# Kernel tuning notes

Hardware: AMD Instinct MI355X
Metric: run time of the kernel (lower is better)

The kernel has to match this reference:

```python
import math
import jax, jax.numpy as jnp
from jax import lax
import numpy as np

D_MODEL = 2048
BATCH = 8
SEQ = 2048
DEPTH = 4
DEC_BATCH = 32
DEC_SEQ = 64
PAST_LEN = 1024

CHUNK = 64
D_MIX = D_MODEL
A_HEADS = 4
A_HEAD_DIM = 128
A_WIDTH = A_HEADS * A_HEAD_DIM
IDX_HEADS = 16
IDX_DIM = 64
DSA_TOPK = 256
B_HEADS = 4
B_HEAD_DIM = 128
B_WIDTH = B_HEADS * B_HEAD_DIM
B_PREV_CHUNKS = 8
B_WIN = B_PREV_CHUNKS * CHUNK
REL_CLIP = 128
C_WIDTH = D_MIX - A_WIDTH - B_WIDTH
C_HEAD_DIM = 64
C_HEADS = C_WIDTH // C_HEAD_DIM
C_GROUPS = 4
C_STATE = 128
CONV_W = 4
CONV_DIM = C_WIDTH + 2 * C_GROUPS * C_STATE
D_FF = 4 * D_MODEL
ROPE_THETA = 500000.0
EPS = 1e-5

_COLS = (A_WIDTH, A_WIDTH, A_WIDTH, IDX_HEADS * IDX_DIM, IDX_DIM, IDX_HEADS,
         B_WIDTH, B_WIDTH, B_WIDTH,
         C_WIDTH, CONV_DIM, C_HEADS)
SPLIT_OFFSETS = tuple(int(v) for v in np.cumsum(_COLS)[:-1])
IN_COLS = int(sum(_COLS))


def rms_norm(x, w):
    x32 = x.astype(jnp.float32)
    y = x32 * lax.rsqrt(jnp.mean(x32 * x32, axis=-1, keepdims=True) + EPS)
    return y.astype(x.dtype) * w


def partial_rope(x, pos):
    d = x.shape[-1]
    rot = d // 4
    half = rot // 2
    inv = ROPE_THETA ** (-jnp.arange(half, dtype=jnp.float32) * 2.0 / rot)
    ang = pos.astype(jnp.float32)[:, None] * inv[None, :]
    cos = jnp.cos(ang)[None, :, None, :]
    sin = jnp.sin(ang)[None, :, None, :]
    x32 = x.astype(jnp.float32)
    x1, x2 = x32[..., :half], x32[..., half:rot]
    out = jnp.concatenate([x1 * cos - x2 * sin, x2 * cos + x1 * sin, x32[..., rot:]], axis=-1)
    return out.astype(x.dtype)


def dsa_select_attend(q, qi, wi, k, v, ki, limit, topk):
    S = k.shape[1]
    d = q.shape[-1]
    idx_logits = jnp.einsum('bqhd,bsd->bqhs', qi, ki).astype(jnp.float32) * IDX_DIM ** -0.5
    score = jnp.einsum('bqhs,bqh->bqs', jax.nn.relu(idx_logits), wi.astype(jnp.float32))
    admissible = jnp.arange(S) < limit
    score = jnp.where(admissible[None, None, :], score, -jnp.inf)
    _, sel = lax.top_k(score, topk)
    valid = sel < limit
    kg = jax.vmap(lambda kk, ii: kk[ii])(k, sel)
    vg = jax.vmap(lambda vv, ii: vv[ii])(v, sel)
    logits = jnp.einsum('bqhd,bqkhd->bhqk', q, kg).astype(jnp.float32) * d ** -0.5
    logits = jnp.where(valid[:, None, :, :], logits, -jnp.inf)
    p = jax.nn.softmax(logits, axis=-1).astype(v.dtype)
    return jnp.einsum('bhqk,bqkhd->bqhd', p, vg)


def dsa_prompt(q, qi, wi, k, v, ki):
    b, t = q.shape[:2]
    nc = t // CHUNK
    topk = min(DSA_TOPK, t // 4)

    def one_chunk(c):
        s0 = c * CHUNK
        sl = lambda a: lax.dynamic_slice_in_dim(a, s0, CHUNK, axis=1)
        return dsa_select_attend(sl(q), sl(qi), sl(wi), k, v, ki, s0 + CHUNK, topk)

    o = lax.map(one_chunk, jnp.arange(nc))
    return jnp.moveaxis(o, 0, 1).reshape(b, t, A_HEADS, A_HEAD_DIM)


def dsa_sample(q, qi, wi, k, v, ki):
    L = k.shape[1]
    topk = min(DSA_TOPK, L // 4)

    def one_seq(a):
        return dsa_select_attend(*[z[None] for z in a], L, topk)[0]

    return lax.map(one_seq, (q, qi, wi, k, v, ki))


def rel_bias(table, rel):
    return table[:, jnp.clip(rel, -REL_CLIP, REL_CLIP) + REL_CLIP]


def band_attn_prompt(q, k, v, table):
    b, t, h, d = q.shape
    nc = t // CHUNK
    nb = B_PREV_CHUNKS + 1
    qc = q.reshape(b, nc, CHUNK, h, d)
    pad = ((0, 0), (B_WIN, 0), (0, 0), (0, 0))
    kc = jnp.pad(k, pad).reshape(b, nc + B_PREV_CHUNKS, CHUNK, h, d)
    vc = jnp.pad(v, pad).reshape(b, nc + B_PREV_CHUNKS, CHUNK, h, d)
    band_idx = jnp.arange(nc)[:, None] + jnp.arange(nb)[None, :]
    kb = kc[:, band_idx].reshape(b, nc, nb * CHUNK, h, d)
    vb = vc[:, band_idx].reshape(b, nc, nb * CHUNK, h, d)
    j = jnp.arange(nb * CHUNK)
    rel = (B_WIN + jnp.arange(CHUNK))[:, None] - j[None, :]
    valid = (jnp.arange(nc)[:, None] * CHUNK - B_WIN + j[None, :]) >= 0
    logits = jnp.einsum('bcqhd,bckhd->bchqk', qc, kb).astype(jnp.float32) * d ** -0.5
    logits = logits + rel_bias(table, rel).astype(jnp.float32)[None, None]
    logits = jnp.where(valid[None, :, None, None, :], logits, -jnp.inf)
    p = jax.nn.softmax(logits, axis=-1).astype(v.dtype)
    o = jnp.einsum('bchqk,bckhd->bcqhd', p, vb)
    return o.reshape(b, t, h, d)


def band_attn_sample(q, k_new, v_new, k_buf, v_buf, table):
    t = q.shape[1]
    d = q.shape[-1]
    nbuf = k_buf.shape[1]
    k = jnp.concatenate([k_buf, k_new], axis=1)
    v = jnp.concatenate([v_buf, v_new], axis=1)
    rel = (nbuf + jnp.arange(t))[:, None] - jnp.arange(nbuf + t)[None, :]
    logits = jnp.einsum('bqhd,bkhd->bhqk', q, k).astype(jnp.float32) * d ** -0.5
    logits = logits + rel_bias(table, rel).astype(jnp.float32)[None]
    p = jax.nn.softmax(logits, axis=-1).astype(v.dtype)
    return jnp.einsum('bhqk,bkhd->bqhd', p, v)


def causal_dwconv(x, buf, w, bias):
    t = x.shape[1]
    xp = jnp.concatenate([buf, x], axis=1)
    y = bias + xp[:, 0:t] * w[0]
    for j in range(1, CONV_W):
        y = y + xp[:, j:j + t] * w[j]
    return y, xp[:, -(CONV_W - 1):]


def segsum(a):
    T = a.shape[-1]
    cs = jnp.cumsum(a, axis=-1)
    seg = cs[..., :, None] - cs[..., None, :]
    mask = jnp.tril(jnp.ones((T, T), dtype=bool))
    return jnp.where(mask, seg, -jnp.inf)


def ssd_scan(x, dt, a, bm, cm, h0, block):
    b, L, H, P = x.shape
    nc = L // block
    xd = (x * dt[..., None]).reshape(b, nc, block, H, P)
    ad = (dt * a).reshape(b, nc, block, H).transpose(0, 3, 1, 2)
    bm = bm.reshape(b, nc, block, H, -1)
    cm = cm.reshape(b, nc, block, H, -1)
    a_cs = jnp.cumsum(ad, axis=-1)
    decay_in = jnp.exp(segsum(ad))
    cb = jnp.einsum('bclhn,bcshn->bhcls', cm, bm)
    y_diag = jnp.einsum('bhcls,bcshp->bclhp', cb * decay_in, xd)
    decay_to_end = jnp.exp(a_cs[..., -1:] - a_cs)
    chunk_states = jnp.einsum('bclhn,bhcl,bclhp->bchpn', bm, decay_to_end, xd)
    states = jnp.concatenate([h0[:, None], chunk_states], axis=1)
    chunk_decay = jnp.exp(segsum(jnp.pad(a_cs[..., -1], ((0, 0), (0, 0), (1, 0)))))
    states = jnp.einsum('bhzc,bchpn->bzhpn', chunk_decay, states)
    h_in, h_last = states[:, :-1], states[:, -1]
    y_off = jnp.einsum('bclhn,bchpn,bhcl->bclhp', cm, h_in, jnp.exp(a_cs))
    return (y_diag + y_off).reshape(b, L, H, P), h_last


def ssd_mixer(z, xbc, dt_raw, conv_buf, h0, conv_w, conv_b, dt_bias, a_log, d_skip, gate_norm, block):
    f32 = jnp.float32
    b, t = z.shape[:2]
    xbc_c, new_buf = causal_dwconv(xbc, conv_buf, conv_w, conv_b)
    xbc_c = jax.nn.silu(xbc_c)
    xs, bs, cs = jnp.split(xbc_c, [C_WIDTH, C_WIDTH + C_GROUPS * C_STATE], axis=-1)
    rep = C_HEADS // C_GROUPS
    xs = xs.reshape(b, t, C_HEADS, C_HEAD_DIM).astype(f32)
    bs = jnp.repeat(bs.reshape(b, t, C_GROUPS, C_STATE).astype(f32), rep, axis=2)
    cs = jnp.repeat(cs.reshape(b, t, C_GROUPS, C_STATE).astype(f32), rep, axis=2)
    dt = jax.nn.softplus(dt_raw.astype(f32) + dt_bias.astype(f32))
    a = -jnp.exp(a_log.astype(f32))
    y, h_last = ssd_scan(xs, dt, a, bs, cs, h0.astype(f32), block)
    y = (y + d_skip.astype(f32)[:, None] * xs).reshape(b, t, C_WIDTH)
    g = (y * jax.nn.silu(z.astype(f32))).reshape(b, t, C_GROUPS, C_WIDTH // C_GROUPS)
    g = g * lax.rsqrt(jnp.mean(g * g, axis=-1, keepdims=True) + EPS)
    out = g.reshape(b, t, C_WIDTH).astype(z.dtype) * gate_norm
    return out, h_last.astype(z.dtype), new_buf


def trunk_layer(x, pos, lw, past):
    (norm1, w_in, w_out, b_rel, conv_w, conv_b, dt_bias, a_log, d_skip, gate_norm,
     norm2, w_up, w_down) = lw
    b, t, _ = x.shape
    h = rms_norm(x, norm1)
    proj = jnp.einsum('btd,de->bte', h, w_in)
    aq, ak, av, iq, ik, iw, bq, bk, bv, cz, cxbc, cdt = jnp.split(proj, SPLIT_OFFSETS, axis=-1)
    aq = partial_rope(aq.reshape(b, t, A_HEADS, A_HEAD_DIM), pos)
    ak = partial_rope(ak.reshape(b, t, A_HEADS, A_HEAD_DIM), pos)
    av = av.reshape(b, t, A_HEADS, A_HEAD_DIM)
    iq = partial_rope(iq.reshape(b, t, IDX_HEADS, IDX_DIM), pos)
    ik = partial_rope(ik.reshape(b, t, 1, IDX_DIM), pos)[:, :, 0]
    iw = iw * IDX_HEADS ** -0.5
    bq = bq.reshape(b, t, B_HEADS, B_HEAD_DIM)
    bk = bk.reshape(b, t, B_HEADS, B_HEAD_DIM)
    bv = bv.reshape(b, t, B_HEADS, B_HEAD_DIM)
    if past is None:
        o_a = dsa_prompt(aq, iq, iw, ak, av, ik)
        o_b = band_attn_prompt(bq, bk, bv, b_rel)
        conv_buf = jnp.zeros((b, CONV_W - 1, CONV_DIM), x.dtype)
        h0 = jnp.zeros((b, C_HEADS, C_HEAD_DIM, C_STATE), jnp.float32)
        block = CHUNK
        nkeep = min(B_WIN, t)
        b_k_rows, b_v_rows = bk[:, t - nkeep:], bv[:, t - nkeep:]
    else:
        pk, pv, pki, pbk, pbv, ph, pconv = past
        o_a = dsa_sample(aq, iq, iw,
                         jnp.concatenate([pk, ak], axis=1),
                         jnp.concatenate([pv, av], axis=1),
                         jnp.concatenate([pki, ik], axis=1))
        o_b = band_attn_sample(bq, bk, bv, pbk, pbv, b_rel)
        conv_buf, h0, block = pconv, ph, t
        b_k_rows, b_v_rows = bk, bv
    o_c, h_last, conv_new = ssd_mixer(cz, cxbc, cdt, conv_buf, h0, conv_w, conv_b,
                                      dt_bias, a_log, d_skip, gate_norm, block)
    mix = jnp.concatenate([o_a.reshape(b, t, A_WIDTH), o_b.reshape(b, t, B_WIDTH), o_c], axis=-1)
    x = x + jnp.einsum('bte,ed->btd', mix, w_out)
    u = jax.nn.relu(jnp.einsum('btd,df->btf', rms_norm(x, norm2), w_up))
    x = x + jnp.einsum('btf,fd->btd', jnp.square(u), w_down)
    return x, (ak, av, ik, b_k_rows, b_v_rows, h_last, conv_new)


def stack_states(states):
    return [jnp.stack([s[i] for s in states], axis=0) for i in range(7)]


def setup_inputs(seed: int = 0) -> dict:
    key = jax.random.key(seed)
    ks = jax.random.split(key, 24)
    f32 = jnp.float32
# ... rest of the reference not shown
```

## Files before the change

### kernel.hip

```cpp
#include <hip/hip_runtime.h>
#include <cstdio>
#include <cstdint>
#include <cstddef>
namespace pg8 {
#define PG8_LAS __attribute__((address_space(3)))
typedef unsigned short bf16_t;
typedef short bf16x8 __attribute__((ext_vector_type(8)));
typedef float f32x4 __attribute__((ext_vector_type(4)));
typedef unsigned u32x4 __attribute__((ext_vector_type(4)));
constexpr int BM = 256, BK = 64, HALF = 128, HTB = HALF * BK * 2  , STAGE_BYTES = 8 * HTB, NXCD = 8, WGM = 8;

__host__ __device__ __forceinline__ int lds_byte(int r, int c) { const int st = (r >> 4) * 2 + (c >> 5), rr = r & 15, cc = c & 31, ob = rr * 64 + cc * 2; return st * 1024 + (ob ^ (((ob >> 9) & 1) << 5)); }
__host__ __device__ __forceinline__ void stage_rc(int b, int& R, int& C) { const int st = b / 1024, sb = b % 1024, swz = sb ^ (((sb >> 9) & 1) << 5); R = (st >> 1) * 16 + swz / 64; C = (st & 1) * 32 + (swz % 64) / 2; }
__host__ __device__ __forceinline__ int perm32(int rho) { const int n = rho >> 4, i = rho & 15; return 8 * (i >> 2) + 4 * n + (i & 3); }

struct Unit { int pm, pn; };
struct Gemm { const bf16_t* A; const bf16_t* Bt; int M, N, K; };

struct StaticOrder {
    int nM, nN, nwg, G, c;
    __host__ __device__ void init(int M, int N, int G_, int c_) { nM = M / BM; nN = N / BM; nwg = nM * nN; G = G_; c = c_; }
    __host__ __device__ bool next(int i, Unit& u) const {
        const long L = (long)i * G + c; if (L >= nwg) return false;
        int wgid = (int)L; { const int q = nwg / NXCD, r = nwg % NXCD, xcd = wgid % NXCD, off = wgid / NXCD; wgid = (xcd < r ? xcd * (q + 1) : r * (q + 1) + (xcd - r) * q) + off; }
// ... 366 lines not shown
}
DI void sincos_tab(float ang, float& c, float& s) {
    const double a = (double)ang; const double kq = rint(a * 0.63661977236758134308); const double x = a - kq * 1.57079632679489661923; const double x2 = x * x;
    const double sn = x * (1.0 + x2 * (-1.0 / 6 + x2 * (1.0 / 120 + x2 * (-1.0 / 5040 + x2 * (1.0 / 362880 + x2 * (-1.0 / 39916800 + x2 * (1.0 / 6227020800.0)))))));
    const double cn = 1.0 + x2 * (-0.5 + x2 * (1.0 / 24 + x2 * (-1.0 / 720 + x2 * (1.0 / 40320 + x2 * (-1.0 / 3628800 + x2 * (1.0 / 479001600 + x2 * (-1.0 / 87178291200.0)))))));
    const int q = ((int)kq) & 3;
    const double cc = (q == 0) ? cn : (q == 1) ? -sn : (q == 2) ? -cn : sn;
    const double sc = (q == 0) ? sn : (q == 1) ? cn : (q == 2) ? -sn : -cn;
    c = (float)cc; s = (float)sc;
}
DI void p0_prologue(const Ctx& C, const Args& A) {
    LAS float* scr = (LAS float*)(C.lds + C.wave * 16384);
    const int gw = C.bid * NWAVES + C.wave, NGW = C.G * NWAVES;
    constexpr int I_IN = (DM / 64) * (INC / 32), I_OUT = (DM / 64) * (DM / 32), I_UP = (DM / 64) * (DFF / 32), I_DN = (DFF / 64) * (DM / 32), I_L = I_IN + I_OUT + I_UP + I_DN;
    for (int it = gw; it < DEPTH * I_L; it += NGW) {
        const int l = it / I_L; int r = it % I_L;
        if (r < I_IN) { p0_transpose_item(A.in[10] + (size_t)l * DM * INC, DM, INC, w_in_t(C, l), scr, r, C.lane); continue; } r -= I_IN;
        if (r < I_OUT) { p0_transpose_item(A.in[11] + (size_t)l * DM * DM, DM, DM, w_out_t(C, l), scr, r, C.lane); continue; } r -= I_OUT;
        if (r < I_UP) { p0_transpose_item(A.in[20] + (size_t)l * DM * DFF, DM, DFF, w_up_t(C, l), scr, r, C.lane); continue; } r -= I_UP;
        p0_transpose_item(A.in[21] + (size_t)l * DFF * DM, DFF, DM, w_dn_t(C, l), scr, r, C.lane);
    }
    { const int gt = C.bid * NTHR + C.tid, NGT = C.G * NTHR; constexpr int CH_L = (INP - INC) * DM / 8;
      for (int i = gt; i < DEPTH * CH_L; i += NGT) { const int l = i / CH_L, c = i % CH_L; ((u32x4*)(w_in_t(C, l) + (size_t)INC * DM))[c] = (u32x4){0u, 0u, 0u, 0u}; }
      float* ra = ws_f(C, WS_ROPE); float* ri = ra + 2048 * 16 * 2;
      for (int i = gt; i < 2048 * 24; i += NGT) { const int pos = i / 24, k = i % 24; const bool isa = k < 16; const int fi = isa ? k : k - 16;
          const double ex = isa ? (double)fi / 16.0 : (double)fi / 8.0; const float inv = (float)exp2(-ex * 18.931568569324174  );
          const float ang = (float)pos * inv; float c, s; sincos_tab(ang, c, s);
          float* dst = isa ? ra + (pos * 16 + fi) * 2 : ri + (pos * 8 + fi) * 2; dst[0] = c; dst[1] = s; } }
    for (int m = gw; m < NTOK; m += NGW) { const float* src = m < NTP ? A.in[0] + (size_t)m * DM : A.in[1] + (size_t)(m - NTP) * DM;
        rms_row(src, ws_f(C, WS_X) + (size_t)m * DM, A.in[9], ws_bf(C, WS_H) + (size_t)m * DM, nullptr, C.lane); }
}

DI void cvt_store8(const bf16* src, float* dst) {
    const u32x4 v = *(const u32x4*)src; float f[8]; unpack8(v, f);
    ((f32x4*)dst)[0] = (f32x4){f[0], f[1], f[2], f[3]}; ((f32x4*)dst)[1] = (f32x4){f[4], f[5], f[6], f[7]};
}
DI void m0_row(const Ctx& C, const Args& A, int l, int r, int lane) {
    bf16* P = ws_bf(C, WS_PU) + (size_t)r * INP;
    const bool smp = r >= NTP; int b, t, pos;
    if (!smp) { b = r >> 11; t = r & 2047; pos = t; } else { const int rr = r - NTP; b = rr >> 6; t = rr & 63; pos = PAST + t; }
    float* out = C.out;
    float* o_ak = smp ? out + OFF_S_AK + ((size_t)(l * DBAT + b) * DSEQ + t) * 512 : out + OFF_P_AK + ((size_t)(l * NB + b) * SEQ + t) * 512;
    float* o_av = smp ? out + OFF_S_AV + ((size_t)(l * DBAT + b) * DSEQ + t) * 512 : out + OFF_P_AV + ((size_t)(l * NB + b) * SEQ + t) * 512;
    float* o_ki = smp ? out + OFF_S_KI + ((size_t)(l * DBAT + b) * DSEQ + t) * 64 : out + OFF_P_KI + ((size_t)(l * NB + b) * SEQ + t) * 64;
    const float* ropeA = ws_f(C, WS_ROPE) + (size_t)pos * 32; const float* ropeI = ws_f(C, WS_ROPE) + 2048 * 32 + (size_t)pos * 16;
    {
        const int i = lane & 15, c1 = (lane >> 4) * 128 + i, c2 = c1 + 16; const float cs = ropeA[2 * i], sn = ropeA[2 * i + 1];
        float x1 = bf2f(P[C_AQ + c1]), x2 = bf2f(P[C_AQ + c2]);
        P[C_AQ + c1] = f2bf(x1 * cs - x2 * sn); P[C_AQ + c2] = f2bf(x2 * cs + x1 * sn);
        x1 = bf2f(P[C_AK + c1]); x2 = bf2f(P[C_AK + c2]);
        const float y1 = x1 * cs - x2 * sn, y2 = x2 * cs + x1 * sn;
        P[C_AK + c1] = f2bf(y1); P[C_AK + c2] = f2bf(y2); o_ak[c1] = y1; o_ak[c2] = y2;
    }
    if (lane < 48) { const int col = (lane / 12) * 128 + 32 + (lane % 12) * 8; cvt_store8(P + C_AK + col, o_ak + col); }
    cvt_store8(P + C_AV + lane * 8, o_av + lane * 8);
#pragma unroll
    for (int k = 0; k < 2; ++k) {
        const int pid = lane + 64 * k, i = pid & 7, c1 = C_IQ + (pid >> 3) * 64 + i, c2 = c1 + 8; const float cs = ropeI[2 * i], sn = ropeI[2 * i + 1];
        const float x1 = bf2f(P[c1]), x2 = bf2f(P[c2]);
        P[c1] = f2bf(x1 * cs - x2 * sn); P[c2] = f2bf(x2 * cs + x1 * sn);
    }
    if (lane < 8) { const int i = lane; const float cs = ropeI[2 * i], sn = ropeI[2 * i + 1];
        const float x1 = bf2f(P[C_IK + i]), x2 = bf2f(P[C_IK + i + 8]); const float y1 = x1 * cs - x2 * sn, y2 = x2 * cs + x1 * sn;
        P[C_IK + i] = f2bf(y1); P[C_IK + i + 8] = f2bf(y2); o_ki[i] = y1; o_ki[i + 8] = y2;
    } else if (lane < 14) { const int col = 16 + (lane - 8) * 8; cvt_store8(P + C_IK + col, o_ki + col); }
    const bool keep = smp || t >= SEQ - BWIN;
    if (keep) {
        const size_t ro = smp ? ((size_t)(l * DBAT + b) * DSEQ + t) * 512 : ((size_t)(l * NB + b) * BWIN + (t - (SEQ - BWIN))) * 512;
        float* o_bk = out + (smp ? OFF_S_BK : OFF_P_BK) + ro; float* o_bv = out + (smp ? OFF_S_BV : OFF_P_BV) + ro;
        cvt_store8(P + C_BK + lane * 8, o_bk + lane * 8); cvt_store8(P + C_BV + lane * 8, o_bv + lane * 8);
    }
    if (lane < 16) { const float x = bf2f(P[C_DT + lane]) + A.in[15][l * 16 + lane];
        const float sp = x > 20.f ? x : log1pf(__expf(x)); ws_f(C, WS_DTS)[(size_t)r * 16 + lane] = sp; }
    const float* cw = A.in[13] + (size_t)l * 4 * 2048; const float* cb = A.in[14] + (size_t)l * 2048;
    const float* sconv = A.in[8] + (size_t)(l * DBAT + b) * 3 * 2048;
    bf16* xo = ws_bf(C, WS_XBC) + (size_t)r * 2048;
    const int stt = smp ? DSEQ - 3 : SEQ - 3;
    float* o_conv = (t >= stt) ? (smp ? out + OFF_S_CONV + ((size_t)(l * DBAT + b) * 3 + (t - stt)) * 2048 : out + OFF_P_CONV + ((size_t)(l * NB + b) * 3 + (t - stt)) * 2048) : nullptr;
#pragma unroll 1
    for (int it = 0; it < 4; ++it) {
        const int ch = (lane + 64 * it) * 8;
        float acc[8], x[8];
        { const f32x4 b0 = *(const f32x4*)(cb + ch), b1 = *(const f32x4*)(cb + ch + 4); acc[0] = b0.x; acc[1] = b0.y; acc[2] = b0.z; acc[3] = b0.w; acc[4] = b1.x; acc[5] = b1.y; acc[6] = b1.z; acc[7] = b1.w; }
#pragma unroll
        for (int j = 0; j < 4; ++j) {
            const int tt = t - 3 + j; bool have = true;
            if (tt >= 0) { unpack8(*(const u32x4*)(P + (ptrdiff_t)(j - 3) * INP + C_XBC + ch), x); }
            else if (smp) { const float* sp = sconv + (size_t)(3 + tt) * 2048 + ch; const f32x4 s0 = *(const f32x4*)sp, s1 = *(const f32x4*)(sp + 4);
                x[0] = s0.x; x[1] = s0.y; x[2] = s0.z; x[3] = s0.w; x[4] = s1.x; x[5] = s1.y; x[6] = s1.z; x[7] = s1.w; }
            else have = false;
            if (have) { const f32x4 w0 = *(const f32x4*)(cw + j * 2048 + ch), w1 = *(const f32x4*)(cw + j * 2048 + ch + 4);
                acc[0] += x[0] * w0.x; acc[1] += x[1] * w0.y; acc[2] += x[2] * w0.z; acc[3] += x[3] * w0.w; acc[4] += x[4] * w1.x; acc[5] += x[5] * w1.y; acc[6] += x[6] * w1.z; acc[7] += x[7] * w1.w; }
        }
        if (o_conv) { ((f32x4*)(o_conv + ch))[0] = (f32x4){x[0], x[1], x[2], x[3]}; ((f32x4*)(o_conv + ch))[1] = (f32x4){x[4], x[5], x[6], x[7]}; }
#pragma unroll
        for (int k = 0; k < 8; ++k) acc[k] = acc[k] / (1.f + __expf(-acc[k]));
        *(u32x4*)(xo + ch) = pack8(acc);
    }
}
DI void cvt_chunks(const float* src, bf16* dst, size_t nchunk, size_t gt, size_t ngt) {
    for (size_t i = gt; i < nchunk; i += ngt) { const f32x4 a = ((const f32x4*)src)[2 * i], b = ((const f32x4*)src)[2 * i + 1];
        u32x4 o; o.x = pk2(a.x, a.y); o.y = pk2(a.z, a.w); o.z = pk2(b.x, b.y); o.w = pk2(b.z, b.w); ((u32x4*)dst)[i] = o; }
}
DI void m0_phase(const Ctx& C, const Args& A, int l) {
    const int gw = C.bid * NWAVES + C.wave, NGW = C.G * NWAVES;
    for (int r = gw; r < NTOK; r += NGW) m0_row(C, A, l, r, C.lane);
    const size_t gt = (size_t)C.bid * NTHR + C.tid, ngt = (size_t)C.G * NTHR;
    cvt_chunks(A.in[2] + (size_t)l * DBAT * PAST * 512, ws_bf(C, WS_CAK), (size_t)DBAT * PAST * 512 / 8, gt, ngt);
    cvt_chunks(A.in[3] + (size_t)l * DBAT * PAST * 512, ws_bf(C, WS_CAV), (size_t)DBAT * PAST * 512 / 8, gt, ngt);
    cvt_chunks(A.in[4] + (size_t)l * DBAT * PAST * 64, ws_bf(C, WS_CKI), (size_t)DBAT * PAST * 64 / 8, gt, ngt);
    cvt_chunks(A.in[5] + (size_t)l * DBAT * BWIN * 512, ws_bf(C, WS_CBK), (size_t)DBAT * BWIN * 512 / 8, gt, ngt);
    cvt_chunks(A.in[6] + (size_t)l * DBAT * BWIN * 512, ws_bf(C, WS_CBV), (size_t)DBAT * BWIN * 512 / 8, gt, ngt);
}

struct KVSrc { const bf16* k0; const bf16* v0; int s0; int n0; const bf16* k1; const bf16* v1; int s1; };
template <int MODE>
DI void attn_unit(const Ctx& C, const bf16* Qp, int qstride, const KVSrc& S, int tile_lo, int tile_hi, bf16* Op, int ostride) {
    int tid = C.tid, lane = C.lane; asm volatile("" : "+v"(tid), "+v"(lane));
    const int w = C.wave, r = lane & 31, hh = lane >> 5;
    const int head = w >> 1, q = (w & 1) * 32 + r;
    LAS unsigned char* Vs = C.lds + ATT_V;
    bf16x8 qf[8];
    { const bf16* qrow = Qp + (size_t)q * qstride + head * 128 + 8 * hh;
#pragma unroll
      for (int ks = 0; ks < 8; ++ks) qf[ks] = *(const bf16x8*)(qrow + 16 * ks); }
    f32x16 o[4];
#pragma unroll
    for (int d = 0; d < 4; ++d)
#pragma unroll
        for (int i = 0; i < 16; ++i) o[d][i] = 0.f;
    float m = -1e30f, lsum = 0.f;
    constexpr float SC2 = 0.08838834764831845f * 1.4426950408889634f;
    constexpr float L2E = 1.4426950408889634f;
    bf16x8 kf[8]; u32x4 vr[4];
#define ATT_KLOAD(tile_) do { const int key_ = (tile_) * 32 + r; const bf16* kp_ = (key_ < S.n0 ? S.k0 + (ptrdiff_t)key_ * S.s0 : S.k1 + (ptrdiff_t)(key_ - S.n0) * S.s1) + head * 128 + 8 * hh; \
        _Pragma("unroll") for (int ks_ = 0; ks_ < 8; ++ks_) kf[ks_] = *(const bf16x8*)(kp_ + 16 * ks_); } while (0)
#define ATT_VLOAD(tile_) do { _Pragma("unroll") for (int i_ = 0; i_ < 4; ++i_) { const int ci_ = tid + 512 * i_, row_ = ci_ >> 6, ch_ = ci_ & 63, key_ = (tile_) * 32 + row_; \
        const bf16* vp_ = key_ < S.n0 ? S.v0 + (ptrdiff_t)key_ * S.s0 : S.v1 + (ptrdiff_t)(key_ - S.n0) * S.s1; vr[i_] = *(const u32x4*)(vp_ + ch_ * 8); } } while (0)
#define ATT_VSTORE(buf_) do { _Pragma("unroll") for (int i_ = 0; i_ < 4; ++i_) { const int ci_ = tid + 512 * i_, row_ = ci_ >> 6, ch_ = ci_ & 63; \
        *(LAS u32x4*)(Vs + (buf_) * (32 * VSTR) + row_ * VSTR + ch_ * 16) = vr[i_]; } } while (0)
    ATT_KLOAD(tile_lo); ATT_VLOAD(tile_lo);
    __syncthreads();
    ATT_VSTORE(0);
    if (tile_lo + 1 < tile_hi) ATT_VLOAD(tile_lo + 1);
    __syncthreads();
    const int i16 = lane & 15;
    LAS unsigned char* vbase = Vs + (4 * hh + (i16 >> 2)) * VSTR + (head * 128 + 16 * ((lane >> 4) & 1) + 4 * (i16 & 3)) * 2;
    const LAS float* btab = (const LAS float*)(C.lds + ATT_SEL) + head * 257;
    const LAS unsigned* sel = (const LAS unsigned*)(C.lds + ATT_SEL) + q * 64;
#pragma unroll 1
    for (int tile = tile_lo; tile < tile_hi; ++tile) {
        const int cur = (tile - tile_lo) & 1;
        f32x16 s;
#pragma unroll
        for (int i = 0; i < 16; ++i) s[i] = 0.f;
#pragma unroll
        for (int ks = 0; ks < 8; ++ks) s = mfma32(kf[ks], qf[ks], s);
        if (tile + 1 < tile_hi) ATT_KLOAD(tile + 1);
        if (MODE == 0) {
            const unsigned wd = sel[tile] >> (4 * hh);
#pragma unroll
            for (int i = 0; i < 16; ++i) s[i] = ((wd >> ((i & 3) + 8 * (i >> 2))) & 1u) ? s[i] * SC2 : -INFINITY;
        } else {
            if (tile <= 11) { const float bb = btab[256] * L2E;
#pragma unroll
                for (int i = 0; i < 16; ++i) s[i] = s[i] * SC2 + bb;
            } else {
#pragma unroll
                for (int i = 0; i < 16; ++i) { int rel = BWIN + q - (tile * 32 + crow(i, hh)); rel = rel > 128 ? 128 : rel; s[i] = s[i] * SC2 + btab[rel + 128] * L2E; }
            }
        }
        float mx = s[0];
#pragma unroll
        for (int i = 1; i < 16; ++i) mx = fmaxf(mx, s[i]);
        mx = fmaxf(mx, __shfl_xor(mx, 32));
        const float mn = fmaxf(m, mx), alpha = __builtin_amdgcn_exp2f(m - mn);
        float rs = 0.f;
#pragma unroll
        for (int i = 0; i < 16; ++i) { s[i] = __builtin_amdgcn_exp2f(s[i] - mn); rs += s[i]; }
        rs += __shfl_xor(rs, 32);
        lsum = lsum * alpha + rs; m = mn;
#pragma unroll
        for (int d = 0; d < 4; ++d)
#pragma unroll
            for (int i = 0; i < 16; ++i) o[d][i] *= alpha;
        bf16x8 pf[2];
#pragma unroll
        for (int s2 = 0; s2 < 2; ++s2) { u32x4 pk; pk.x = pk2(s[8 * s2], s[8 * s2 + 1]); pk.y = pk2(s[8 * s2 + 2], s[8 * s2 + 3]); pk.z = pk2(s[8 * s2 + 4], s[8 * s2 + 5]); pk.w = pk2(s[8 * s2 + 6], s[8 * s2 + 7]);
            pf[s2] = __builtin_bit_cast(bf16x8, pk); }
        LAS unsigned char* vb = vbase + cur * (32 * VSTR);
#pragma unroll
        for (int d = 0; d < 4; ++d)
#pragma unroll
            for (int s2 = 0; s2 < 2; ++s2) {
                const s16x4 lo = tr_read(vb + (16 * s2) * VSTR + d * 64), hi = tr_read(vb + (16 * s2 + 8) * VSTR + d * 64);
                const bf16x8 vt = __builtin_shufflevector(lo, hi, 0, 1, 2, 3, 4, 5, 6, 7);
                o[d] = mfma32(vt, pf[s2], o[d]);
            }
        if (tile + 1 < tile_hi) { ATT_VSTORE(cur ^ 1); if (tile + 2 < tile_hi) ATT_VLOAD(tile + 2); }
        __syncthreads();
    }
#undef ATT_KLOAD
#undef ATT_VLOAD
#undef ATT_VSTORE
    const float inv = 1.0f / lsum;
    bf16* orow = Op + (size_t)q * ostride + head * 128 + 4 * hh;
#pragma unroll
    for (int d = 0; d < 4; ++d)
#pragma unroll
        for (int g = 0; g < 4; ++g) { u32x2 p; p.x = pk2(o[d][4 * g] * inv, o[d][4 * g + 1] * inv); p.y = pk2(o[d][4 * g + 2] * inv, o[d][4 * g + 3] * inv);
            *(u32x2*)(orow + 32 * d + 8 * g) = p; }
}

DI unsigned fkey(float f) { const unsigned u = __float_as_uint(f); return (u & 0x80000000u) ? ~u : (u | 0x80000000u); }
DI void dsa_unit(const Ctx& C, int l, int u) {
    int lane = C.lane; asm volatile("" : "+v"(lane));
    const int w = C.wave, r = lane & 31, hh = lane >> 5;
    const bf16* PROJ = ws_bf(C, WS_PU);
    int qrow0, NT, limit; KVSrc S; const bf16* ik0; const bf16* ik1; int iks0, ikn0;
    if (u < 256) { const int c = 31 - (u >> 3), b = u & 7; qrow0 = b * SEQ + c * 64; NT = 2 * (c + 1); limit = 64 * (c + 1);
        const bf16* base = PROJ + (size_t)(b * SEQ) * INP;
        S.k0 = base + C_AK; S.v0 = base + C_AV; S.s0 = INP; S.n0 = limit; S.k1 = S.k0; S.v1 = S.v0; S.s1 = INP;
        ik0 = base + C_IK; iks0 = INP; ikn0 = limit; ik1 = ik0;
    } else { const int b = u - 256; qrow0 = NTP + b * DSEQ; NT = (PAST + DSEQ) / 32; limit = PAST + DSEQ;
        const bf16* nb = PROJ + (size_t)qrow0 * INP;
        S.k0 = ws_bf(C, WS_CAK) + (size_t)b * PAST * 512; S.v0 = ws_bf(C, WS_CAV) + (size_t)b * PAST * 512; S.s0 = 512; S.n0 = PAST; S.k1 = nb + C_AK; S.v1 = nb + C_AV; S.s1 = INP;
        ik0 = ws_bf(C, WS_CKI) + (size_t)b * PAST * 64; iks0 = 64; ikn0 = PAST; ik1 = nb + C_IK;
    }
    float* SC = ws_f(C, WS_SC) + (size_t)C.bid * 64 * 2048;
    LAS unsigned* SEL = (LAS unsigned*)(C.lds + ATT_SEL);
#pragma unroll 1
    for (int pass = 0; pass < 2; ++pass) {
        bf16x8 af[2][4]; float wt[2][16];
#pragma unroll
        for (int np = 0; np < 2; ++np) { const int pp = pass * 2 + np;
            const bf16* ap = PROJ + (size_t)(qrow0 + 8 * w + 2 * pp + (r >> 4)) * INP + C_IQ + (r & 15) * 64 + 8 * hh;
#pragma unroll
            for (int ks = 0; ks < 4; ++ks) af[np][ks] = *(const bf16x8*)(ap + 16 * ks);
#pragma unroll
            for (int i = 0; i < 16; ++i) { const int qi = 8 * w + 2 * pp + (i >> 3), hd = (i & 3) + 8 * ((i >> 2) & 1) + 4 * hh;
                wt[np][i] = bf2f(PROJ[(size_t)(qrow0 + qi) * INP + C_IW + hd]) * (0.25f * 0.125f); } }
        bf16x8 bk[4], bn[4];
#define IDX_LOAD(dst_, tile_) do { const int key_ = (tile_) * 32 + r; const bf16* kp_ = (key_ < ikn0 ? ik0 + (size_t)key_ * iks0 : ik1 + (size_t)(key_ - ikn0) * INP) + 8 * hh; \
            _Pragma("unroll") for (int ks_ = 0; ks_ < 4; ++ks_) dst_[ks_] = *(const bf16x8*)(kp_ + 16 * ks_); } while (0)
        IDX_LOAD(bn, 0);
#pragma unroll 1
        for (int tile = 0; tile < NT; ++tile) {
#pragma unroll
            for (int ks = 0; ks < 4; ++ks) bk[ks] = bn[ks];
            if (tile + 1 < NT) IDX_LOAD(bn, tile + 1);
#pragma unroll
            for (int np = 0; np < 2; ++np) {
                f32x16 acc;
#pragma unroll
                for (int i = 0; i < 16; ++i) acc[i] = 0.f;
#pragma unroll
                for (int ks = 0; ks < 4; ++ks) acc = mfma32(af[np][ks], bk[ks], acc);
                float p0 = 0.f, p1 = 0.f;
#pragma unroll
                for (int i = 0; i < 8; ++i) { p0 += fmaxf(acc[i], 0.f) * wt[np][i]; p1 += fmaxf(acc[8 + i], 0.f) * wt[np][8 + i]; }
                const float t0 = p0 + __shfl_xor(p0, 32), t1 = p1 + __shfl_xor(p1, 32);
                const int ql = 8 * w + 2 * (pass * 2 + np) + hh;
                SC[(size_t)ql * 2048 + tile * 32 + r] = hh ? t1 : t0;
            }
        }
    }
#undef IDX_LOAD
    asm volatile("s_waitcnt vmcnt(0)" ::: "memory");
#pragma unroll 1
    for (int pp = 0; pp < 4; ++pp) {
        const int ql = 8 * w + 2 * pp + hh;
        unsigned v[64];
#pragma unroll
        for (int i = 0; i < 64; ++i) { const float f = (i < NT) ? __hip_atomic_load(SC + (size_t)ql * 2048 + i * 32 + r, __ATOMIC_RELAXED, __HIP_MEMORY_SCOPE_AGENT) : -INFINITY; v[i] = fkey(f); }
        unsigned T = 0u;
        if (limit > 256) {
#pragma unroll 1
            for (int bit = 31; bit >= 8; --bit) {
                const unsigned cand = T | (1u << bit); int c0 = 0, c1 = 0;
#pragma unroll
                for (int i = 0; i < 64; ++i) { const unsigned long long mk = __ballot(v[i] >= cand); c0 += __popc((unsigned)mk); c1 += __popc((unsigned)(mk >> 32)); }
                if ((hh ? c1 : c0) >= 256) T = cand;
            }
        }
#pragma unroll
        for (int i = 0; i < 64; ++i) { unsigned long long mk = __ballot(v[i] >= T); if (i >= NT) mk = 0ull;
            if (lane == 0) { SEL[(8 * w + 2 * pp) * 64 + i] = (unsigned)mk; SEL[(8 * w + 2 * pp + 1) * 64 + i] = (unsigned)(mk >> 32); } }
    }
    __syncthreads();
    attn_unit<0>(C, PROJ + (size_t)qrow0 * INP + C_AQ, INP, S, 0, NT, ws_bf(C, WS_MIX) + (size_t)qrow0 * DM, DM);
}

DI void band_unit(const Ctx& C, const Args& A, int l, int u) {
    const bf16* PROJ = ws_bf(C, WS_PU);
    int qrow0, tlo; KVSrc S;
    if (u < 256) { const int c = 31 - (u >> 3), b = u & 7; qrow0 = b * SEQ + c * 64; tlo = c < 8 ? (8 - c) * 2 : 0;
        const bf16* base = PROJ + ((ptrdiff_t)b * SEQ + c * 64 - BWIN) * INP;
        S.k0 = base + C_BK; S.v0 = base + C_BV; S.s0 = INP; S.n0 = BWIN + 64; S.k1 = S.k0; S.v1 = S.v0; S.s1 = INP;
    } else { const int b = u - 256; qrow0 = NTP + b * DSEQ; tlo = 0;
        const bf16* nb = PROJ + (size_t)qrow0 * INP;
        S.k0 = ws_bf(C, WS_CBK) + (size_t)b * BWIN * 512; S.v0 = ws_bf(C, WS_CBV) + (size_t)b * BWIN * 512; S.s0 = 512; S.n0 = BWIN; S.k1 = nb + C_BK; S.v1 = nb + C_BV; S.s1 = INP;
    }
    LAS float* bt = (LAS float*)(C.lds + ATT_SEL);
    const float* brel = A.in[12] + (size_t)l * 4 * 257;
    for (int i = C.tid; i < 4 * 257; i += NTHR) bt[i] = brel[i];
    __syncthreads();
    attn_unit<1>(C, PROJ + (size_t)qrow0 * INP + C_BQ, INP, S, tlo, (BWIN + 64) / 32, ws_bf(C, WS_MIX) + (size_t)qrow0 * DM + 512, DM);
}

DI void ssd_unit(const Ctx& C, const Args& A, int l, int row0, int nchunks, int h, const float* h0, float* hout) {
    int tid = C.tid, lane = C.lane; asm volatile("" : "+v"(tid), "+v"(lane));
    const int w = C.wave, r = lane & 31, hh = lane >> 5, g = h >> 2;
    LAS unsigned char* L = C.lds;
    LAS unsigned char* Cs = L + SSD_CS; LAS unsigned char* Bs = L + SSD_BS; LAS unsigned char* XD = L + SSD_XD; LAS unsigned char* XDW = L + SSD_XDW; LAS unsigned char* Ms = L + SSD_MS; LAS unsigned char* Ys = L + SSD_Y;
    LAS float* v_acs = (LAS float*)(L + SSD_VEC); LAS float* v_e = v_acs + 64;
    const bf16* XBC = ws_bf(C, WS_XBC); const bf16* PROJ = ws_bf(C, WS_PU); const float* DTS = ws_f(C, WS_DTS); float* G = ws_f(C, WS_G);
    const float a_h = -expf(A.in[16][l * 16 + h]); const float dsk = A.in[17][l * 16 + h];
    const int erow = tid >> 3, ech = tid & 7;
    f32x16 Hacc[2];
#pragma unroll
    for (int pb = 0; pb < 2; ++pb)
#pragma unroll
        for (int i = 0; i < 16; ++i) Hacc[pb][i] = 0.f;
    u32x4 pC[2], pB[2], pX, pZ; float pDt;
#define SSD_LOAD(c_) do { const int rb_ = row0 + (c_) * 64; \
        _Pragma("unroll") for (int i_ = 0; i_ < 2; ++i_) { const int ci_ = tid + 512 * i_; const bf16* src_ = XBC + (size_t)(rb_ + (ci_ >> 4)) * 2048 + g * 128 + (ci_ & 15) * 8; pB[i_] = *(const u32x4*)(src_ + 1024); pC[i_] = *(const u32x4*)(src_ + 1536); } \
        pX = *(const u32x4*)(XBC + (size_t)(rb_ + erow) * 2048 + h * 64 + ech * 8); pZ = *(const u32x4*)(PROJ + (size_t)(rb_ + erow) * INP + C_CZ + h * 64 + ech * 8); \
        pDt = DTS[(size_t)(rb_ + lane) * 16 + h]; } while (0)
    SSD_LOAD(0);
    __syncthreads();
    if (w >= 4) { const int nb = w - 4;
#pragma unroll
        for (int pb = 0; pb < 2; ++pb)
#pragma unroll
            for (int i = 0; i < 16; ++i) { const int p = 32 * pb + crow(i, hh), n = 32 * nb + r; const float v = h0 ? h0[p * 128 + n] : 0.f; Hacc[pb][i] = v;
                *(LAS bf16*)(L + SSD_HS + p * HSTR + n * 2) = f2bf(v); } }
#pragma unroll 1
    for (int c = 0; c < nchunks; ++c) {
        const int rbase = row0 + c * 64;
        LAS unsigned char* Hcur = L + SSD_HS + (c & 1) * 64 * HSTR; LAS unsigned char* Hnxt = L + SSD_HS + ((c + 1) & 1) * 64 * HSTR;
        const float dtl = pDt; float acs = dtl * a_h;
#pragma unroll
        for (int o = 1; o < 64; o <<= 1) { const float t = __shfl_up(acs, o); if (lane >= o) acs += t; }
        const float Atot = __shfl(acs, 63);
        const float wl = __expf(Atot - acs);
        if (w == 0) { v_acs[lane] = acs; v_e[lane] = __expf(acs); }
#pragma unroll
        for (int i = 0; i < 2; ++i) { const int ci = tid + 512 * i, row = ci >> 4, ch = ci & 15; *(LAS u32x4*)(Bs + row * CSTR + ch * 16) = pB[i]; *(LAS u32x4*)(Cs + row * CSTR + ch * 16) = pC[i]; }
        float xraw[8]; unpack8(pX, xraw); const u32x4 zc = pZ;
        { float xd[8], xw[8]; const float dt = __shfl(dtl, erow & 63), wv = __shfl(wl, erow & 63);
#pragma unroll
          for (int k = 0; k < 8; ++k) { xd[k] = xraw[k] * dt; xw[k] = xd[k] * wv; }
          *(LAS u32x4*)(XD + erow * XSTR + ech * 16) = pack8(xd); *(LAS u32x4*)(XDW + erow * XSTR + ech * 16) = pack8(xw); }
        if (c + 1 < nchunks) SSD_LOAD(c + 1);
        __syncthreads();
        if (w < 4) {
            const int lb = w >> 1, sb = w & 1; f32x16 acc;
#pragma unroll
            for (int i = 0; i < 16; ++i) acc[i] = 0.f;
            if (sb <= lb) {
#pragma unroll
                for (int ks = 0; ks < 8; ++ks) { const bf16x8 a = *(const LAS bf16x8*)(Cs + (32 * lb + r) * CSTR + (16 * ks + 8 * hh) * 2), b = *(const LAS bf16x8*)(Bs + (32 * sb + r) * CSTR + (16 * ks + 8 * hh) * 2);
                    acc = mfma32(a, b, acc); } }
            const int s = 32 * sb + r; const float acs_s = v_acs[s];
#pragma unroll
            for (int i = 0; i < 16; ++i) { const int lr = 32 * lb + crow(i, hh); const float v = (s <= lr) ? acc[i] * __expf(v_acs[lr] - acs_s) : 0.f; *(LAS bf16*)(Ms + lr * MSTR + s * 2) = f2bf(v); }
        } else {
            const int nb = w - 4; const float dec = __expf(Atot);
#pragma unroll
            for (int pb = 0; pb < 2; ++pb) {
#pragma unroll
                for (int i = 0; i < 16; ++i) Hacc[pb][i] *= dec;
#pragma unroll
                for (int ks = 0; ks < 4; ++ks) { const bf16x8 a = trfrag(XDW, XSTR, 16 * ks, 32 * pb, lane), b = trfrag(Bs, CSTR, 16 * ks, 32 * nb, lane); Hacc[pb] = mfma32(a, b, Hacc[pb]); }
#pragma unroll
                for (int i = 0; i < 16; ++i) *(LAS bf16*)(Hnxt + (32 * pb + crow(i, hh)) * HSTR + (32 * nb + r) * 2) = f2bf(Hacc[pb][i]);
            }
        }
        __syncthreads();
        if (w < 4) {
            const int lb = w >> 1, pb = w & 1; f32x16 yd, yo;
#pragma unroll
            for (int i = 0; i < 16; ++i) { yd[i] = 0.f; yo[i] = 0.f; }
#pragma unroll
            for (int ks = 0; ks < 4; ++ks) { const bf16x8 a = *(const LAS bf16x8*)(Ms + (32 * lb + r) * MSTR + (16 * ks + 8 * hh) * 2), b = trfrag(XD, XSTR, 16 * ks, 32 * pb, lane); yd = mfma32(a, b, yd); }
#pragma unroll
            for (int ks = 0; ks < 8; ++ks) { const bf16x8 a = *(const LAS bf16x8*)(Cs + (32 * lb + r) * CSTR + (16 * ks + 8 * hh) * 2), b = *(const LAS bf16x8*)(Hcur + (32 * pb + r) * HSTR + (16 * ks + 8 * hh) * 2); yo = mfma32(a, b, yo); }
            const int p = 32 * pb + r;
#pragma unroll
            for (int i = 0; i < 16; ++i) { const int lr = 32 * lb + crow(i, hh); *(LAS float*)(Ys + lr * YSTR + p * 4) = yd[i] + v_e[lr] * yo[i]; }
        }
        __syncthreads();
        {
            float z[8]; unpack8(zc, z);
            const f32x4 y0 = *(const LAS f32x4*)(Ys + erow * YSTR + ech * 32), y1 = *(const LAS f32x4*)(Ys + erow * YSTR + ech * 32 + 16);
            float y[8] = {y0.x, y0.y, y0.z, y0.w, y1.x, y1.y, y1.z, y1.w};
#pragma unroll
            for (int k = 0; k < 8; ++k) { const float yy = y[k] + dsk * xraw[k]; y[k] = yy * z[k] / (1.f + __expf(-z[k])); }
            float* gp = G + (size_t)(rbase + erow) * 1024 + h * 64 + ech * 8;
            ((f32x4*)gp)[0] = (f32x4){y[0], y[1], y[2], y[3]}; ((f32x4*)gp)[1] = (f32x4){y[4], y[5], y[6], y[7]};
        }
    }
#undef SSD_LOAD
    if (w >= 4) { const int nb = w - 4;
#pragma unroll
        for (int pb = 0; pb < 2; ++pb)
#pragma unroll
            for (int i = 0; i < 16; ++i) hout[(32 * pb + crow(i, hh)) * 128 + 32 * nb + r] = Hacc[pb][i]; }
}

DI void gate_norm_phase(const Ctx& C, const Args& A, int l) {
    const int gw = C.bid * NWAVES + C.wave, NGW = C.G * NWAVES; const float* gn = A.in[18] + (size_t)l * 1024;
    for (int m = gw; m < NTOK; m += NGW) { const float* grow = ws_f(C, WS_G) + (size_t)m * 1024; bf16* orow = ws_bf(C, WS_MIX) + (size_t)m * DM + 1024;
#pragma unroll
        for (int g = 0; g < 4; ++g) { const f32x4 v = ((const f32x4*)grow)[g * 64 + C.lane]; const float ss = wave_sum((v.x * v.x + v.y * v.y) + (v.z * v.z + v.w * v.w));
            const float rs = 1.0f / sqrtf(ss * (1.0f / 256.f) + EPS); const f32x4 wv = ((const f32x4*)gn)[g * 64 + C.lane]; const f32x4 o = v * rs * wv;
            u32x2 p; p.x = pk2(o.x, o.y); p.y = pk2(o.z, o.w); ((u32x2*)orow)[g * 64 + C.lane] = p; } }
}
DI void norm_phase(const Ctx& C, const float* w, bf16* outb, float* outf) {
    const int gw = C.bid * NWAVES + C.wave, NGW = C.G * NWAVES;
    for (int m = gw; m < NTOK; m += NGW) rms_row(ws_f(C, WS_X) + (size_t)m * DM, nullptr, w, outb ? outb + (size_t)m * DM : nullptr, outf ? outf + (size_t)m * DM : nullptr, C.lane);
}

#ifndef MK_ONE_LAUNCH
#define MK_ONE_LAUNCH 1
#endif
#ifndef PHASE_MASK
#define PHASE_MASK 0xFFFF
#endif
#define EN(k) (((PHASE_MASK) >> (k)) & 1)
constexpr int PH_PER_LAYER = 9, NPHASE = 1 + DEPTH * PH_PER_LAYER;
__global__ void __launch_bounds__(NTHR, 2) fwd(Args args) {
    extern __shared__ __attribute__((aligned(16))) unsigned char lds_raw[];
    Ctx C;
    C.lds = (LAS unsigned char*)lds_raw;
    C.tid = threadIdx.x; C.lane = C.tid & 63; C.wave = __builtin_amdgcn_readfirstlane(C.tid >> 6); C.G = gridDim.x; C.bid = blockIdx.x;
    C.ws = args.ws; C.out = args.out; C.ctl = (unsigned*)(args.ws + WS_CTL);
    const Args& A = args;
    for (int u = C.tid; u < (LDS_BYTES - LDSCTL_OFF) / 4; u += NTHR) ((LAS unsigned*)(C.lds + LDSCTL_OFF))[u] = 0u;
    __syncthreads();
    const int lo = args.ph_lo, hi = args.ph_hi;
    const bool multi = (hi - lo) > 1;
    XcdBarrier bar; bar.bar = C.ctl + CW_BAR; bar.x = 0; bar.st = (volatile LAS unsigned*)(C.lds + LDSCTL_OFF);
    if (multi) bar = xcd_barrier_post(C.ctl + CW_BAR, (volatile LAS unsigned*)(C.lds + LDSCTL_OFF));
#define IN(k) (lo <= (k) && (k) < hi)
#define FRESH() do { int t_ = threadIdx.x; asm volatile("" : "+v"(t_)); C.tid = t_; C.lane = t_ & 63; int w_ = __builtin_amdgcn_readfirstlane(t_ >> 6); asm volatile("" : "+s"(w_)); C.wave = w_; } while (0)
#define SEAM(k) do { if (IN((k) + 1)) xcd_barrier(bar); } while (0)

    if (EN(0) && IN(0)) { p0_prologue(C, A);
#if defined(PROBE_P02)
        __syncthreads(); p0_prologue(C, A);
#endif
        SEAM(0); }
#pragma unroll 1
    for (int l = 0; l < DEPTH; ++l) {
        const int pb = 1 + PH_PER_LAYER * l;
        if (EN(1) && IN(pb + 0)) { FRESH();
            pg8::Gemm g{ws_bf(C, WS_H), w_in_t(C, l), NTOK, INP, DM}; pg8::StaticOrder S; S.init(NTOK, INP, C.G, C.bid);
            pg8::EpiBf16<0> E{ws_bf(C, WS_PU), INP};
            pg8::gemm_phase<pg8::EpiBf16<0>, pg8::StaticOrder, true, true>(C.lds, g, S, E);
            SEAM(pb + 0);
        }
        if (EN(2) && IN(pb + 1)) { FRESH(); m0_phase(C, A, l); SEAM(pb + 1); }
        if (IN(pb + 2)) { FRESH();
            unsigned* qh = C.ctl + CW_Q + 64 * (l * 4);
            if (EN(3)) for (;;) { const int u = q_next(C, qh); if (u >= NB * 16) break;
                ssd_unit(C, A, l, (u >> 4) * SEQ, SEQ / 64, u & 15, nullptr, C.out + OFF_P_SSM + ((size_t)(l * NB + (u >> 4)) * 16 + (u & 15)) * 8192); }
            if (EN(4)) for (;;) { const int u = q_next(C, qh + 64); if (u >= 288) break; dsa_unit(C, l, u); }
            if (EN(5)) for (;;) { const int u = q_next(C, qh + 128); if (u >= 288) break; band_unit(C, A, l, u); }
            if (EN(3)) for (;;) { const int u = q_next(C, qh + 192); if (u >= DBAT * 16) break;
                ssd_unit(C, A, l, NTP + (u >> 4) * DSEQ, 1, u & 15, A.in[7] + ((size_t)(l * DBAT + (u >> 4)) * 16 + (u & 15)) * 8192, C.out + OFF_S_SSM + ((size_t)(l * DBAT + (u >> 4)) * 16 + (u & 15)) * 8192); }
#if defined(PROBE_MIX2)
            { unsigned* qh2 = C.ctl + CW_Q + 64 * (16 + l * 4);
            for (;;) { const int u = q_next(C, qh2); if (u >= NB * 16) break;
                ssd_unit(C, A, l, (u >> 4) * SEQ, SEQ / 64, u & 15, nullptr, C.out + OFF_P_SSM + ((size_t)(l * NB + (u >> 4)) * 16 + (u & 15)) * 8192); }
            for (;;) { const int u = q_next(C, qh2 + 64); if (u >= 288) break; dsa_unit(C, l, u); }
            for (;;) { const int u = q_next(C, qh2 + 128); if (u >= 288) break; band_unit(C, A, l, u); }
            for (;;) { const int u = q_next(C, qh2 + 192); if (u >= DBAT * 16) break;
                ssd_unit(C, A, l, NTP + (u >> 4) * DSEQ, 1, u & 15, A.in[7] + ((size_t)(l * DBAT + (u >> 4)) * 16 + (u & 15)) * 8192, C.out + OFF_S_SSM + ((size_t)(l * DBAT + (u >> 4)) * 16 + (u & 15)) * 8192); } }
#endif
            SEAM(pb + 2);
        }
        if (EN(6) && IN(pb + 3)) { FRESH(); gate_norm_phase(C, A, l); SEAM(pb + 3); }
        if (EN(7) && IN(pb + 4)) { FRESH();
            pg8::Gemm g{ws_bf(C, WS_MIX), w_out_t(C, l), NTOK, DM, DM}; pg8::StaticOrder S; S.init(NTOK, DM, C.G, C.bid);
            pg8::EpiResF32 E{ws_f(C, WS_X), DM};
            pg8::gemm_phase<pg8::EpiResF32, pg8::StaticOrder, true, true>(C.lds, g, S, E);
            SEAM(pb + 4);
        }
        if (EN(8) && IN(pb + 5)) { FRESH(); norm_phase(C, A.in[19] + (size_t)l * DM, ws_bf(C, WS_H), nullptr); SEAM(pb + 5); }
        if (EN(9) && IN(pb + 6)) { FRESH();
            pg8::Gemm g{ws_bf(C, WS_H), w_up_t(C, l), NTOK, DFF, DM}; pg8::StaticOrder S; S.init(NTOK, DFF, C.G, C.bid);
            pg8::EpiBf16<1> E{ws_bf(C, WS_PU), DFF};
            pg8::gemm_phase<pg8::EpiBf16<1>, pg8::StaticOrder, true, true>(C.lds, g, S, E);
#if defined(PROBE_UP2)
            __syncthreads(); pg8::gemm_phase<pg8::EpiBf16<1>, pg8::StaticOrder, true, true>(C.lds, g, S, E);
#endif
            SEAM(pb + 6);
        }
        if (EN(10) && IN(pb + 7)) { FRESH();
            pg8::Gemm g{ws_bf(C, WS_PU), w_dn_t(C, l), NTOK, DM, DFF}; pg8::StaticOrder S; S.init(NTOK, DM, C.G, C.bid);
            pg8::EpiResF32 E{ws_f(C, WS_X), DM};
            pg8::gemm_phase<pg8::EpiResF32, pg8::StaticOrder, true, true>(C.lds, g, S, E);
            SEAM(pb + 7);
        }
        if (EN(8) && IN(pb + 8)) { FRESH();
            if (l + 1 < DEPTH) norm_phase(C, A.in[9] + (size_t)(l + 1) * DM, ws_bf(C, WS_H), nullptr);
            else norm_phase(C, A.in[22], nullptr, C.out);
            SEAM(pb + 8);
        }
    }
#undef IN
#undef SEAM
}

extern "C" void kernel_launch(void* const* d_in, const int* in_sizes, int n_in, void* d_out, int out_size, void* d_ws, size_t ws_size, hipStream_t stream) {
    static int grid = 0;
    if (grid == 0) {
        if (n_in != 23 || in_sizes[0] != NTP * DM || (size_t)out_size != OUT_TOTAL || ws_size < WS_END) {
            fprintf(stderr, "kernel_launch: unexpected shapes (n_in %d, in0 %d, out %d, ws %zu; need ws >= %zu); nothing launched\n", n_in, n_in > 0 ? in_sizes[0] : -1, out_size, ws_size, (size_t)WS_END); grid = -1; return; }
        int dev = 0, cus = 0, per_cu = 0;
        if (hipGetDevice(&dev) != hipSuccess || hipDeviceGetAttribute(&cus, hipDeviceAttributeMultiprocessorCount, dev) != hipSuccess) { fprintf(stderr, "kernel_launch: device query failed\n"); grid = -1; return; }
        if (hipFuncSetAttribute((const void*)fwd, hipFuncAttributeMaxDynamicSharedMemorySize, LDS_BYTES) != hipSuccess) { fprintf(stderr, "kernel_launch: hipFuncSetAttribute failed\n"); grid = -1; return; }
        if (hipOccupancyMaxActiveBlocksPerMultiprocessor(&per_cu, (const void*)fwd, NTHR, LDS_BYTES) != hipSuccess || per_cu < 1)
            fprintf(stderr, "kernel_launch: note: occupancy query reports %d workgroups per CU\n", per_cu);
        (void)hipGetLastError();
        grid = cus < 256 ? cus : 256;
    }
    if (grid < 0) return;
    if (hipMemsetAsync((char*)d_ws + WS_CTL, 0, CTL_ZERO_BYTES, stream) != hipSuccess) { fprintf(stderr, "kernel_launch: memset failed\n"); return; }
    Args a{};
    for (int i = 0; i < 23; ++i) a.in[i] = (const float*)d_in[i];
    a.out = (float*)d_out; a.ws = (unsigned char*)d_ws;
#if MK_ONE_LAUNCH
    a.ph_lo = 0; a.ph_hi = NPHASE;
    hipLaunchKernelGGL(fwd, dim3(grid), dim3(NTHR), LDS_BYTES, stream, a);
#else
    for (int p = 0; p < NPHASE; ++p) { a.ph_lo = p; a.ph_hi = p + 1; hipLaunchKernelGGL(fwd, dim3(grid), dim3(NTHR), LDS_BYTES, stream, a); }
#endif
    const hipError_t le = hipPeekAtLastError();
    if (le != hipSuccess) fprintf(stderr, "kernel_launch: launch failed: %s\n", hipGetErrorName(le));
}
```

Measured before the change: 11.11 ms.

## Streamline sparse and band attention softmax and top-k selection

```diff
diff --git a/kernel.hip b/kernel.hip
--- a/kernel.hip
+++ b/kernel.hip
@@ -542,38 +542,40 @@
     for (int tile = tile_lo; tile < tile_hi; ++tile) {
         const int cur = (tile - tile_lo) & 1;
         f32x16 s;
-#pragma unroll
-        for (int i = 0; i < 16; ++i) s[i] = 0.f;
+        if (MODE == 0) {
+            const unsigned nwd = ~(sel[tile] >> (4 * hh));
+#pragma unroll
+            for (int i = 0; i < 16; ++i) { const int mb = ((int)(nwd << (31 - ((i & 3) + 8 * (i >> 2))))) >> 31; s[i] = __int_as_float(mb & (int)0xFF800000); }
+        } else {
+            if (tile <= 11) { const float bb = btab[256] * (L2E / SC2);
+#pragma unroll
+                for (int i = 0; i < 16; ++i) s[i] = bb;
+            } else {
+#pragma unroll
+                for (int i = 0; i < 16; ++i) { int rel = BWIN + q - (tile * 32 + crow(i, hh)); rel = rel > 128 ? 128 : rel; s[i] = btab[rel + 128] * (L2E / SC2); }
+            }
+        }
 #pragma unroll
         for (int ks = 0; ks < 8; ++ks) s = mfma32(kf[ks], qf[ks], s);
         if (tile + 1 < tile_hi) ATT_KLOAD(tile + 1);
-        if (MODE == 0) {
-            const unsigned wd = sel[tile] >> (4 * hh);
-#pragma unroll
-            for (int i = 0; i < 16; ++i) s[i] = ((wd >> ((i & 3) + 8 * (i >> 2))) & 1u) ? s[i] * SC2 : -INFINITY;
-        } else {
-            if (tile <= 11) { const float bb = btab[256] * L2E;
-#pragma unroll
-                for (int i = 0; i < 16; ++i) s[i] = s[i] * SC2 + bb;
-            } else {
-#pragma unroll
-                for (int i = 0; i < 16; ++i) { int rel = BWIN + q - (tile * 32 + crow(i, hh)); rel = rel > 128 ? 128 : rel; s[i] = s[i] * SC2 + btab[rel + 128] * L2E; }
-            }
-        }
         float mx = s[0];
 #pragma unroll
         for (int i = 1; i < 16; ++i) mx = fmaxf(mx, s[i]);
-        mx = fmaxf(mx, __shfl_xor(mx, 32));
-        const float mn = fmaxf(m, mx), alpha = __builtin_amdgcn_exp2f(m - mn);
+        mx = fmaxf(mx, __shfl_xor(mx, 32)) * SC2;
+        const bool need = mx > m + 8.0f;
+        if (__any(need)) {
+            const float mn = need ? mx : m, alpha = __builtin_amdgcn_exp2f(m - mn);
+            lsum *= alpha; m = mn;
+#pragma unroll
+            for (int d = 0; d < 4; ++d)
+#pragma unroll
+                for (int i = 0; i < 16; ++i) o[d][i] *= alpha;
+        }
         float rs = 0.f;
 #pragma unroll
-        for (int i = 0; i < 16; ++i) { s[i] = __builtin_amdgcn_exp2f(s[i] - mn); rs += s[i]; }
+        for (int i = 0; i < 16; ++i) { s[i] = __builtin_amdgcn_exp2f(__builtin_fmaf(s[i], SC2, -m)); rs += s[i]; }
         rs += __shfl_xor(rs, 32);
-        lsum = lsum * alpha + rs; m = mn;
-#pragma unroll
-        for (int d = 0; d < 4; ++d)
-#pragma unroll
-            for (int i = 0; i < 16; ++i) o[d][i] *= alpha;
+        lsum += rs;
         bf16x8 pf[2];
 #pragma unroll
         for (int s2 = 0; s2 < 2; ++s2) { u32x4 pk; pk.x = pk2(s[8 * s2], s[8 * s2 + 1]); pk.y = pk2(s[8 * s2 + 2], s[8 * s2 + 3]); pk.z = pk2(s[8 * s2 + 4], s[8 * s2 + 5]); pk.w = pk2(s[8 * s2 + 6], s[8 * s2 + 7]);
@@ -603,6 +605,26 @@
 }
 
 DI unsigned fkey(float f) { const unsigned u = __float_as_uint(f); return (u & 0x80000000u) ? ~u : (u | 0x80000000u); }
+template <int NR>
+DI void topk_pair(const float* SCq  , LAS unsigned* SELa  , int NT, int r, int hh, int lane) {
+    unsigned v[NR];
+#pragma unroll
+    for (int i = 0; i < NR; ++i) { const float f = (i < NT) ? __hip_atomic_load(SCq + i * 32 + r, __ATOMIC_RELAXED, __HIP_MEMORY_SCOPE_AGENT) : -INFINITY; v[i] = fkey(f); }
+    unsigned T = 0u;
+#pragma unroll 1
+    for (int bit = 31; bit >= 8; --bit) {
+        const unsigned cand = T | (1u << bit); unsigned cnt = 0u;
+#pragma unroll
+        for (int i = 0; i < NR; ++i) asm("v_cmp_ge_u32 vcc, %1, %2\n\tv_addc_co_u32 %0, vcc, 0, %0, vcc" : "+v"(cnt) : "v"(v[i]), "v"(cand) : "vcc");
+        unsigned t0 = 0u, t1 = 0u;
+#pragma unroll
+        for (int b = 0; b < 7; ++b) { const unsigned long long mk = __ballot((cnt >> b) & 1u); t0 += (unsigned)__popc((unsigned)mk) << b; t1 += (unsigned)__popc((unsigned)(mk >> 32)) << b; }
+        if ((hh ? t1 : t0) >= 256u) T = cand;
+    }
+#pragma unroll
+    for (int i = 0; i < NR; ++i) { unsigned long long mk = __ballot(v[i] >= T); if (i >= NT) mk = 0ull;
+        if (lane == 0) { SELa[i] = (unsigned)mk; SELa[64 + i] = (unsigned)(mk >> 32); } }
+}
 DI void dsa_unit(const Ctx& C, int l, int u) {
     int lane = C.lane; asm volatile("" : "+v"(lane));
     const int w = C.wave, r = lane & 31, hh = lane >> 5;
@@ -619,6 +641,7 @@
     }
     float* SC = ws_f(C, WS_SC) + (size_t)C.bid * 64 * 2048;
     LAS unsigned* SEL = (LAS unsigned*)(C.lds + ATT_SEL);
+    if (limit > 256) {
 #pragma unroll 1
     for (int pass = 0; pass < 2; ++pass) {
         bf16x8 af[2][4]; float wt[2][16];
@@ -659,23 +682,14 @@
     asm volatile("s_waitcnt vmcnt(0)" ::: "memory");
 #pragma unroll 1
     for (int pp = 0; pp < 4; ++pp) {
-        const int ql = 8 * w + 2 * pp + hh;
-        unsigned v[64];
-#pragma unroll
-        for (int i = 0; i < 64; ++i) { const float f = (i < NT) ? __hip_atomic_load(SC + (size_t)ql * 2048 + i * 32 + r, __ATOMIC_RELAXED, __HIP_MEMORY_SCOPE_AGENT) : -INFINITY; v[i] = fkey(f); }
-        unsigned T = 0u;
-        if (limit > 256) {
-#pragma unroll 1
-            for (int bit = 31; bit >= 8; --bit) {
-                const unsigned cand = T | (1u << bit); int c0 = 0, c1 = 0;
-#pragma unroll
-                for (int i = 0; i < 64; ++i) { const unsigned long long mk = __ballot(v[i] >= cand); c0 += __popc((unsigned)mk); c1 += __popc((unsigned)(mk >> 32)); }
-                if ((hh ? c1 : c0) >= 256) T = cand;
-            }
-        }
-#pragma unroll
-        for (int i = 0; i < 64; ++i) { unsigned long long mk = __ballot(v[i] >= T); if (i >= NT) mk = 0ull;
-            if (lane == 0) { SEL[(8 * w + 2 * pp) * 64 + i] = (unsigned)mk; SEL[(8 * w + 2 * pp + 1) * 64 + i] = (unsigned)(mk >> 32); } }
+        const float* SCq = SC + (size_t)(8 * w + 2 * pp + hh) * 2048; LAS unsigned* SELa = SEL + (8 * w + 2 * pp) * 64;
+        if (NT <= 16) topk_pair<16>(SCq, SELa, NT, r, hh, lane);
+        else if (NT <= 32) topk_pair<32>(SCq, SELa, NT, r, hh, lane);
+        else if (NT <= 48) topk_pair<48>(SCq, SELa, NT, r, hh, lane);
+        else topk_pair<64>(SCq, SELa, NT, r, hh, lane);
+    }
+    } else {
+        for (int i = lane; i < 8 * 64; i += 64) SEL[8 * w * 64 + i] = ((i & 63) < NT) ? 0xffffffffu : 0u;
     }
     __syncthreads();
     attn_unit<0>(C, PROJ + (size_t)qrow0 * INP + C_AQ, INP, S, 0, NT, ws_bf(C, WS_MIX) + (size_t)qrow0 * DM, DM);
@@ -860,13 +874,13 @@
             if (EN(5)) for (;;) { const int u = q_next(C, qh + 128); if (u >= 288) break; band_unit(C, A, l, u); }
             if (EN(3)) for (;;) { const int u = q_next(C, qh + 192); if (u >= DBAT * 16) break;
                 ssd_unit(C, A, l, NTP + (u >> 4) * DSEQ, 1, u & 15, A.in[7] + ((size_t)(l * DBAT + (u >> 4)) * 16 + (u & 15)) * 8192, C.out + OFF_S_SSM + ((size_t)(l * DBAT + (u >> 4)) * 16 + (u & 15)) * 8192); }
-#if defined(PROBE_MIX2)
+#if defined(PROBE_MIXK)
             { unsigned* qh2 = C.ctl + CW_Q + 64 * (16 + l * 4);
-            for (;;) { const int u = q_next(C, qh2); if (u >= NB * 16) break;
+            if (PROBE_MIXK & 1) for (;;) { const int u = q_next(C, qh2); if (u >= NB * 16) break;
                 ssd_unit(C, A, l, (u >> 4) * SEQ, SEQ / 64, u & 15, nullptr, C.out + OFF_P_SSM + ((size_t)(l * NB + (u >> 4)) * 16 + (u & 15)) * 8192); }
-            for (;;) { const int u = q_next(C, qh2 + 64); if (u >= 288) break; dsa_unit(C, l, u); }
-            for (;;) { const int u = q_next(C, qh2 + 128); if (u >= 288) break; band_unit(C, A, l, u); }
-            for (;;) { const int u = q_next(C, qh2 + 192); if (u >= DBAT * 16) break;
+            if (PROBE_MIXK & 2) for (;;) { const int u = q_next(C, qh2 + 64); if (u >= 288) break; dsa_unit(C, l, u); }
+            if (PROBE_MIXK & 4) for (;;) { const int u = q_next(C, qh2 + 128); if (u >= 288) break; band_unit(C, A, l, u); }
+            if (PROBE_MIXK & 8) for (;;) { const int u = q_next(C, qh2 + 192); if (u >= DBAT * 16) break;
                 ssd_unit(C, A, l, NTP + (u >> 4) * DSEQ, 1, u & 15, A.in[7] + ((size_t)(l * DBAT + (u >> 4)) * 16 + (u & 15)) * 8192, C.out + OFF_S_SSM + ((size_t)(l * DBAT + (u >> 4)) * 16 + (u & 15)) * 8192); } }
 #endif
             SEAM(pb + 2);
```

Result: no change. 10.95 ms (-1.5%).
